# Kernel optimization log

Hardware: AMD Instinct MI355X
Metric: run time of the kernel (lower is better)

The kernel has to match this reference:

```python
"""Hybrid bidirectional encoder layer applied to two request groups with shared weights.
Per layer: RMSNorm -> one combined input projection whose columns are split between two parallel
head groups (A: chunked spatial-gating MLP, B: mixture of dilated sliding-window attentions with ALiBi,
combined by softmax denominators) -> per-group RMSNorm -> concat -> one output projection -> residual;
RMSNorm -> 4-head cross-attention into 256 memory tokens -> residual;
RMSNorm -> gated MLP with centred depthwise conv (width 3) -> residual. Final RMSNorm.
Inputs: x_prompt (BATCH,SEQ,D_MODEL), x_sample (DEC_BATCH,DEC_SEQ,D_MODEL),
mem_prompt (BATCH,N_MEM,D_MODEL), mem_sample (DEC_BATCH,N_MEM,D_MODEL), per-layer weights stacked on a leading DEPTH axis.
Outputs: (y_prompt (BATCH,SEQ,D_MODEL), y_sample (DEC_BATCH,DEC_SEQ,D_MODEL)).
"""
import jax, jax.numpy as jnp
from jax import lax


D_MODEL = 4096
BATCH = 1
SEQ = 16384
DEPTH = 1
DEC_BATCH = 8
DEC_SEQ = 2048

HEAD_DIM = 128
A_HEADS = 16
A_WIDTH = A_HEADS * HEAD_DIM
CHUNK = 128
B_HEADS = 16
B_WIDTH = B_HEADS * HEAD_DIM
DILATION_PATTERNS = ((128, 1), (512, 4), (2048, 16))
MIX_WIDTH = A_WIDTH + B_WIDTH
IN_WIDTH = 2 * A_WIDTH + 3 * B_WIDTH
N_MEM = 256
X_HEADS = 4
X_WIDTH = X_HEADS * HEAD_DIM
D_FF = 11008
CONV_WIDTH = 3
EPS = 1e-6
NEG = -1e30


def rmsnorm(x, g):
    xf = x.astype(jnp.float32)
    y = xf * lax.rsqrt(jnp.mean(xf * xf, axis=-1, keepdims=True) + EPS)
    return (y * g.astype(jnp.float32)).astype(x.dtype)


def layernorm(x, g, b):
    xf = x.astype(jnp.float32)
    mu = jnp.mean(xf, axis=-1, keepdims=True)
    var = jnp.mean(jnp.square(xf - mu), axis=-1, keepdims=True)
    y = (xf - mu) * lax.rsqrt(var + EPS)
    return (y * g.astype(jnp.float32) + b.astype(jnp.float32)).astype(x.dtype)


def alibi_slopes(n_heads):
    return jnp.exp2(-8.0 * jnp.arange(1, n_heads + 1, dtype=jnp.float32) / n_heads)


def spatial_gating(z, ln_g, ln_b, w_s, b_s):
    u, v = jnp.split(z, 2, axis=-1)
    v = layernorm(v, ln_g, ln_b)
    B, S, _ = v.shape
    v = v.reshape(B, S // CHUNK, CHUNK, A_HEADS, HEAD_DIM)
    mixed = jnp.einsum('gts,bcsge->bctge', w_s, v) + b_s.T[None, None, :, :, None]
    return u * mixed.reshape(B, S, A_WIDTH)


def dilated_window_attention(q, k, v, slopes, window, dilation):
    B, S, H, E = q.shape
    half = (window // 2) // dilation
    blk = half
    unit = dilation * blk
    Sp = -(-S // unit) * unit
    nb = Sp // unit
    pad = ((0, 0), (0, Sp - S), (0, 0), (0, 0))

    def to_blocks(a):
        return jnp.pad(a, pad).reshape(B, nb, blk, dilation, H, E)

    def with_neighbours(a):
        ap = jnp.pad(a, ((0, 0), (1, 1)) + ((0, 0),) * (a.ndim - 2))
        return jnp.concatenate([ap[:, :-2], ap[:, 1:-1], ap[:, 2:]], axis=2)

    qb = to_blocks(q).astype(jnp.float32)
    kb = with_neighbours(to_blocks(k)).astype(jnp.float32)
    vb = with_neighbours(to_blocks(v)).astype(jnp.float32)
    valid = (jnp.arange(Sp) < S).reshape(1, nb, blk, dilation)
    kvalid = with_neighbours(valid)

    s = jnp.einsum('bnirhe,bnjrhe->bnrhij', qb, kb) * (HEAD_DIM ** -0.5)
    dist = jnp.abs(jnp.arange(3 * blk)[None, :] - blk - jnp.arange(blk)[:, None])
    bias = -slopes[:, None, None] * (dist * dilation).astype(jnp.float32)
    mask = (dist <= half)[None, None, None, None] & kvalid.transpose(0, 1, 3, 2)[:, :, :, None, None, :]
    s = jnp.where(mask, s + bias, NEG)
    m = jnp.max(s, axis=-1, keepdims=True)
    p = jnp.exp(s - m)
    den = jnp.sum(p, axis=-1, keepdims=True)
    o = jnp.einsum('bnrhij,bnjrhe->bnirhe', p / den, vb)
    lse = (m + jnp.log(den))[..., 0]
    o = o.reshape(B, Sp, H, E)[:, :S]
    lse = lse.transpose(0, 1, 4, 2, 3).reshape(B, Sp, H)[:, :S]
    return o, lse


def dilated_attention_mixture(q, k, v):
    slopes = alibi_slopes(B_HEADS)
    outs, lses = [], []
    for window, dilation in DILATION_PATTERNS:
        o, lse = dilated_window_attention(q, k, v, slopes, window, dilation)
        outs.append(o)
        lses.append(lse)
    w = jax.nn.softmax(jnp.stack(lses, axis=0), axis=0)
    o = jnp.einsum('pbsh,pbshe->bshe', w, jnp.stack(outs, axis=0))
    return o.astype(q.dtype)


def memory_cross_attention(h, mem, mem_g, w_xq, w_xkv, w_xo):
    B, S, _ = h.shape
    q = (h @ w_xq).reshape(B, S, X_HEADS, HEAD_DIM)
    kv = (rmsnorm(mem, mem_g) @ w_xkv).reshape(B, mem.shape[1], 2, X_HEADS, HEAD_DIM)
    k, v = kv[:, :, 0], kv[:, :, 1]
    s = jnp.einsum('bshe,bnhe->bhsn', q.astype(jnp.float32), k.astype(jnp.float32)) * (HEAD_DIM ** -0.5)
    p = jax.nn.softmax(s, axis=-1)
    o = jnp.einsum('bhsn,bnhe->bshe', p, v.astype(jnp.float32)).astype(h.dtype)
    return o.reshape(B, S, X_WIDTH) @ w_xo


def conv_gated_ffn(h, w_up, conv_w, conv_b, w_down):
    S = h.shape[1]
    z = h @ w_up
    r = CONV_WIDTH // 2
    zp = jnp.pad(z, ((0, 0), (r, r), (0, 0)))
    z = sum(zp[:, i:i + S] * conv_w[i] for i in range(CONV_WIDTH)) + conv_b
    gate, val = jnp.split(z, 2, axis=-1)
    return (jax.nn.silu(gate) * val) @ w_down


def encoder_layer(x, mem, norm_mix_g, w_in, sg_ln_g, sg_ln_b, sg_w, sg_b, grp_a_g, grp_b_g, w_out,
                  norm_x_g, mem_norm_g, w_xq, w_xkv, w_xo, norm_ffn_g, w_up, conv_w, conv_b, w_down):
    B, S, _ = x.shape
    h = rmsnorm(x, norm_mix_g)
    proj = h @ w_in
    za = proj[..., :2 * A_WIDTH]
    qkv = proj[..., 2 * A_WIDTH:].reshape(B, S, 3, B_HEADS, HEAD_DIM)
    a_out = spatial_gating(jax.nn.gelu(za), sg_ln_g, sg_ln_b, sg_w, sg_b)
    b_out = dilated_attention_mixture(qkv[:, :, 0], qkv[:, :, 1], qkv[:, :, 2]).reshape(B, S, B_WIDTH)
    mixed = jnp.concatenate([rmsnorm(a_out, grp_a_g), rmsnorm(b_out, grp_b_g)], axis=-1)
    x = x + mixed @ w_out
    x = x + memory_cross_attention(rmsnorm(x, norm_x_g), mem, mem_norm_g, w_xq, w_xkv, w_xo)
    x = x + conv_gated_ffn(rmsnorm(x, norm_ffn_g), w_up, conv_w, conv_b, w_down)
    return x


def setup_inputs(seed: int = 0) -> dict:
    key = jax.random.key(seed)
    ks = jax.random.split(key, 24)
    f32 = jnp.float32

    def nrm(k, shape, scale):
        return jax.random.normal(k, shape, f32) * scale

    def gain(k, shape):
        return 1.0 + 0.01 * jax.random.normal(k, shape, f32)

    L = DEPTH
    return {
        'x_prompt': nrm(ks[0], (BATCH, SEQ, D_MODEL), 1.0),
        'x_sample': nrm(ks[1], (DEC_BATCH, DEC_SEQ, D_MODEL), 1.0),
        'mem_prompt': nrm(ks[2], (BATCH, N_MEM, D_MODEL), 1.0),
        'mem_sample': nrm(ks[3], (DEC_BATCH, N_MEM, D_MODEL), 1.0),
        'norm_mix_g': gain(ks[4], (L, D_MODEL)),
        'w_in': nrm(ks[5], (L, D_MODEL, IN_WIDTH), D_MODEL ** -0.5),
        'sg_ln_g': gain(ks[6], (L, A_WIDTH)),
        'sg_ln_b': nrm(ks[7], (L, A_WIDTH), 0.01),
        'sg_w': nrm(ks[8], (L, A_HEADS, CHUNK, CHUNK), CHUNK ** -0.5),
        'sg_b': gain(ks[9], (L, A_HEADS, CHUNK)),
        'grp_a_g': gain(ks[10], (L, A_WIDTH)),
        'grp_b_g': gain(ks[11], (L, B_WIDTH)),
        'w_out': nrm(ks[12], (L, MIX_WIDTH, D_MODEL), MIX_WIDTH ** -0.5),
        'norm_x_g': gain(ks[13], (L, D_MODEL)),
        'mem_norm_g': gain(ks[14], (L, D_MODEL)),
        'w_xq': nrm(ks[15], (L, D_MODEL, X_WIDTH), D_MODEL ** -0.5),
        'w_xkv': nrm(ks[16], (L, D_MODEL, 2 * X_WIDTH), D_MODEL ** -0.5),
        'w_xo': nrm(ks[17], (L, X_WIDTH, D_MODEL), X_WIDTH ** -0.5),
        'norm_ffn_g': gain(ks[18], (L, D_MODEL)),
        'w_up': nrm(ks[19], (L, D_MODEL, 2 * D_FF), D_MODEL ** -0.5),
        'conv_w': nrm(ks[20], (L, CONV_WIDTH, 2 * D_FF), CONV_WIDTH ** -0.5),
        'conv_b': nrm(ks[21], (L, 2 * D_FF), 0.01),
        'w_down': nrm(ks[22], (L, D_FF, D_MODEL), D_FF ** -0.5),
        'final_g': gain(ks[23], (D_MODEL,)),
    }


def reference(x_prompt, x_sample, mem_prompt, mem_sample, norm_mix_g, w_in, sg_ln_g, sg_ln_b, sg_w, sg_b,
              grp_a_g, grp_b_g, w_out, norm_x_g, mem_norm_g, w_xq, w_xkv, w_xo, norm_ffn_g, w_up,
              conv_w, conv_b, w_down, final_g):
    layer_params = (norm_mix_g, w_in, sg_ln_g, sg_ln_b, sg_w, sg_b, grp_a_g, grp_b_g, w_out,
                    norm_x_g, mem_norm_g, w_xq, w_xkv, w_xo, norm_ffn_g, w_up, conv_w, conv_b, w_down)

    def run(x, mem):
        for l in range(DEPTH):
            x = encoder_layer(x, mem, *[p[l] for p in layer_params])
        return rmsnorm(x, final_g)

    y_prompt = run(x_prompt, mem_prompt)
    y_sample = run(x_sample, mem_sample)
    return (y_prompt, y_sample)
```

## Files before the change

kernel.hip:

```cpp
#include <hip/hip_runtime.h>
#include <cstdio>
#include <cstdint>
namespace pg8 {
#define PG8_LAS __attribute__((address_space(3)))
typedef unsigned short bf16_t;
typedef short bf16x8 __attribute__((ext_vector_type(8)));
typedef float f32x4 __attribute__((ext_vector_type(4)));
typedef unsigned u32x4 __attribute__((ext_vector_type(4)));
constexpr int BM = 256, BK = 64, HALF = 128, HTB = HALF * BK * 2  , STAGE_BYTES = 8 * HTB, NXCD = 8, WGM = 8;

__host__ __device__ __forceinline__ int lds_byte(int r, int c) { const int st = (r >> 4) * 2 + (c >> 5), rr = r & 15, cc = c & 31, ob = rr * 64 + cc * 2; return st * 1024 + (ob ^ (((ob >> 9) & 1) << 5)); }
__host__ __device__ __forceinline__ void stage_rc(int b, int& R, int& C) { const int st = b / 1024, sb = b % 1024, swz = sb ^ (((sb >> 9) & 1) << 5); R = (st >> 1) * 16 + swz / 64; C = (st & 1) * 32 + (swz % 64) / 2; }
__host__ __device__ __forceinline__ int perm32(int rho) { const int n = rho >> 4, i = rho & 15; return 8 * (i >> 2) + 4 * n + (i & 3); }

struct Unit { int pm, pn; };
struct Gemm { const bf16_t* A; const bf16_t* Bt; int M, N, K; };

struct StaticOrder {
    int nM, nN, nwg, G, c;
    __host__ __device__ void init(int M, int N, int G_, int c_) { nM = M / BM; nN = N / BM; nwg = nM * nN; G = G_; c = c_; }
    __host__ __device__ bool next(int i, Unit& u) const {
        const long L = (long)i * G + c; if (L >= nwg) return false;
        int wgid = (int)L; { const int q = nwg / NXCD, r = nwg % NXCD, xcd = wgid % NXCD, off = wgid / NXCD; wgid = (xcd < r ? xcd * (q + 1) : r * (q + 1) + (xcd - r) * q) + off; }
        const int nig = WGM * nN, gid = wgid / nig, fm = gid * WGM, gsz = (nM - fm) < WGM ? (nM - fm) : WGM;
        u.pm = fm + ((wgid % nig) % gsz); u.pn = (wgid % nig) / gsz; return true;
    }
    __device__ __forceinline__ void a_ready(const Unit&) const {}
    __device__ __forceinline__ void done(const Unit&) const {}
};

typedef float f32x2 __attribute__((ext_vector_type(2)));
typedef __bf16 bf16x2v __attribute__((ext_vector_type(2)));
__device__ __forceinline__ unsigned cvt_pk_bf16(float lo, float hi) { const f32x2 v = {lo, hi}; return __builtin_bit_cast(unsigned, __builtin_convertvector(v, bf16x2v)); }
__device__ __forceinline__ float gelu_tanh(float x) {
    const float t = x * (1.0f + 0.044715f * x * x) * (-2.3022082f);
    return x * __builtin_amdgcn_rcpf(1.0f + __builtin_amdgcn_exp2f(t));
}
struct EpiInProj {
    static constexpr bool PERM = true, AFTER_DRAIN = false;
    bf16_t* O; int ldc; float qscale;
    __device__ __forceinline__ void operator()(const f32x4 (&acc)[2][2][4][2], const Unit& u, int wr, int wc, int fr, int fq) const {
        const int row0 = u.pm * BM + wr * 64 + fr, col0 = u.pn * BM + wc * 32 + 8 * fq;
        const bool do_gelu = u.pn < 16; const float sc = (u.pn >= 16 && u.pn < 24) ? qscale : 1.0f;
#pragma unroll
        for (int ai = 0; ai < 2; ++ai)
#pragma unroll
            for (int m = 0; m < 4; ++m) { bf16_t* rowp = O + (size_t)(row0 + ai * HALF + m * 16) * ldc + col0;
#pragma unroll
                for (int bj = 0; bj < 2; ++bj) { f32x4 v0 = acc[ai][bj][m][0], v1 = acc[ai][bj][m][1];
                    if (do_gelu) {
#pragma unroll
                        for (int j = 0; j < 4; ++j) { v0[j] = gelu_tanh(v0[j]); v1[j] = gelu_tanh(v1[j]); } }
                    else { v0 = v0 * sc; v1 = v1 * sc; }
                    u32x4 w; w.x = cvt_pk_bf16(v0[0], v0[1]); w.y = cvt_pk_bf16(v0[2], v0[3]); w.z = cvt_pk_bf16(v1[0], v1[1]); w.w = cvt_pk_bf16(v1[2], v1[3]);
                    *(u32x4*)(rowp + bj * HALF) = w; } }
    }
};
struct EpiBf16S {
    static constexpr bool PERM = true, AFTER_DRAIN = false;
    bf16_t* O; int ldc; float scale0; const float* ssq;
    __device__ __forceinline__ void operator()(const f32x4 (&acc)[2][2][4][2], const Unit& u, int wr, int wc, int fr, int fq) const {
        const int row0 = u.pm * BM + wr * 64 + fr, col0 = u.pn * BM + wc * 32 + 8 * fq;
#pragma unroll
        for (int ai = 0; ai < 2; ++ai)
#pragma unroll
            for (int m = 0; m < 4; ++m) { bf16_t* rowp = O + (size_t)(row0 + ai * HALF + m * 16) * ldc + col0;
                const float scale = ssq ? scale0 * __builtin_amdgcn_rsqf(ssq[row0 + ai * HALF + m * 16] * (1.0f / 4096.0f) + 1e-6f) : scale0;
#pragma unroll
                for (int bj = 0; bj < 2; ++bj) { const f32x4 v0 = acc[ai][bj][m][0] * scale, v1 = acc[ai][bj][m][1] * scale;
                    u32x4 w; w.x = cvt_pk_bf16(v0[0], v0[1]); w.y = cvt_pk_bf16(v0[2], v0[3]); w.z = cvt_pk_bf16(v1[0], v1[1]); w.w = cvt_pk_bf16(v1[2], v1[3]);
// ... 411 lines not shown
    const float rstd = 1.0f / sqrtf(wave_sum(s) * (1.f / DM) + EPS);
    GAS v2u* o8 = (GAS v2u*)orow + lane;
#pragma unroll
    for (int j = 0; j < 16; ++j) { const f32x4 gg = gr[64 * j]; v2u w; w.x = pk2(v[j].x * rstd * gg.x, v[j].y * rstd * gg.y); w.y = pk2(v[j].z * rstd * gg.z, v[j].w * rstd * gg.w); o8[64 * j] = w; }
}
__device__ __forceinline__ void rms_row_inplace(float* xrow, const float* g, int lane) {
    GAS f32x4* xr = (GAS f32x4*)xrow + lane; const GAS f32x4* gr = (const GAS f32x4*)g + lane;
    f32x4 v[16]; float s = 0.f;
#pragma unroll
    for (int j = 0; j < 16; ++j) { v[j] = xr[64 * j]; s += (v[j].x * v[j].x + v[j].y * v[j].y) + (v[j].z * v[j].z + v[j].w * v[j].w); }
    const float rstd = 1.0f / sqrtf(wave_sum(s) * (1.f / DM) + EPS);
#pragma unroll
    for (int j = 0; j < 16; ++j) { const f32x4 gg = gr[64 * j]; xr[64 * j] = v[j] * rstd * gg; }
}

template <bool DIL>
__device__ __forceinline__ void attn_tile(f32x16 (&o)[4], float& m, float& l, const bf16x8 (&qf)[8], const bf16* kp, const bf16* vp, size_t vstride4, LAS unsigned char* img, float slope2d, int lane, int kt) {
    const int c = lane & 31, hi = lane >> 5;
    bf16x8 kf[8]; v4u vr[8];
#pragma unroll
    for (int ks = 0; ks < 8; ++ks) kf[ks] = *(const GAS bf16x8*)(kp + 16 * ks);
#pragma unroll
    for (int i = 0; i < 8; ++i) vr[i] = *(const GAS v4u*)(vp + (size_t)i * vstride4);
    f32x16 s;
#pragma unroll
    for (int i = 0; i < 16; ++i) s[i] = 0.f;
#pragma unroll
    for (int ks = 0; ks < 8; ++ks) s = __builtin_amdgcn_mfma_f32_32x32x16_bf16(kf[ks], qf[ks], s, 0, 0, 0);
    LAS unsigned char* wp = img + (lane >> 4) * IMG_PITCH + 16 * (lane & 15);
#pragma unroll
    for (int i = 0; i < 8; ++i) *(LAS v4u*)(wp + 4 * i * IMG_PITCH) = vr[i];
    if (DIL) {
        const int dbase = 32 * kt + 4 * hi - c;
#pragma unroll
        for (int i = 0; i < 16; ++i) { const int diff = dbase + crow(i, 0); const int adi = diff < 0 ? -diff : diff;
            const float v = s[i] - slope2d * (float)adi;
            s[i] = (adi <= 64) ? v : -1e30f; }
    }
    float mx = s[0];
#pragma unroll
    for (int i = 1; i < 16; ++i) mx = fmaxf(mx, s[i]);
    mx = half_swap_max(mx);
    const float mn = fmaxf(m, mx), alpha = __builtin_amdgcn_exp2f(m - mn);
    float ps = 0.f;
#pragma unroll
    for (int i = 0; i < 16; ++i) { s[i] = __builtin_amdgcn_exp2f(s[i] - mn); ps += s[i]; }
    ps = half_swap_sum(ps);
    l = l * alpha + ps; m = mn;
#pragma unroll
    for (int d = 0; d < 4; ++d)
#pragma unroll
        for (int i = 0; i < 16; ++i) o[d][i] *= alpha;
    v4u w0, w1;
    w0.x = pk2(s[0], s[1]); w0.y = pk2(s[2], s[3]); w0.z = pk2(s[4], s[5]); w0.w = pk2(s[6], s[7]);
    w1.x = pk2(s[8], s[9]); w1.y = pk2(s[10], s[11]); w1.z = pk2(s[12], s[13]); w1.w = pk2(s[14], s[15]);
    const bf16x8 pb0 = __builtin_bit_cast(bf16x8, w0), pb1 = __builtin_bit_cast(bf16x8, w1);
    const unsigned rb = (unsigned)(uintptr_t)img + (unsigned)((4 * hi + ((lane & 15) >> 2)) * IMG_PITCH + 32 * ((lane >> 4) & 1) + 8 * (lane & 3));
    LDS_WAIT(); SBAR();
#pragma unroll
    for (int s2 = 0; s2 < 2; ++s2) {
        s16x4 a[4][2];
#pragma unroll
        for (int d = 0; d < 4; ++d)
#pragma unroll
            for (int t = 0; t < 2; ++t) a[d][t] = tr_read(rb + (unsigned)((16 * s2 + 8 * t) * IMG_PITCH + 64 * d));
        LDS_WAIT(); SBAR();
#pragma unroll
        for (int d = 0; d < 4; ++d) o[d] = __builtin_amdgcn_mfma_f32_32x32x16_bf16(PK8(a[d][0], a[d][1]), s2 ? pb1 : pb0, o[d], 0, 0, 0);
    }
}

__device__ __forceinline__ void attn_store(const f32x16 (&o)[4], float l, bf16* orow, int hi) {
    const float inv = 1.0f / l;
#pragma unroll
    for (int d = 0; d < 4; ++d)
#pragma unroll
        for (int g4 = 0; g4 < 4; ++g4) { v2u w; w.x = pk2(o[d][4 * g4] * inv, o[d][4 * g4 + 1] * inv); w.y = pk2(o[d][4 * g4 + 2] * inv, o[d][4 * g4 + 3] * inv);
            *(GAS v2u*)(orow + 32 * d + 8 * g4 + 4 * hi) = w; }
}

struct Args { const float* in[24]; float* out; unsigned char* ws; int ph_lo, ph_hi; };
enum { I_XP = 0, I_XS, I_MEMP, I_MEMS, I_NMIXG, I_WIN, I_SGLNG, I_SGLNB, I_SGW, I_SGB, I_GAG, I_GBG, I_WOUT, I_NXG, I_MEMG, I_WXQ, I_WXKV, I_WXO, I_NFFNG, I_WUP, I_CONVW, I_CONVB, I_WDN, I_FING };

__global__ void __launch_bounds__(NWAVES * 64, 2) fwd_kernel(Args args) {
    extern __shared__ __attribute__((aligned(16))) unsigned char lds_raw[];
    LAS unsigned char* lds = (LAS unsigned char*)lds_raw;
    volatile LAS unsigned* MISC = (volatile LAS unsigned*)(lds + MISC_OFF);
    const int tid = threadIdx.x, lane = tid & 63, wave = __builtin_amdgcn_readfirstlane(tid >> 6);
    const int G = gridDim.x, gw = blockIdx.x * NWAVES + wave, NGW = G * NWAVES;
    unsigned char* ws = args.ws;
    gu32* ctl = (gu32*)(ws + WS_CTL);
    bf16* SGWB = (bf16*)(ws + WS_SGW);
    bf16* Win_t = (bf16*)(ws + WS_WIN); bf16* Wout_t = (bf16*)(ws + WS_WOUT); bf16* Wxq_t = (bf16*)(ws + WS_WXQ); bf16* Wxkv_t = (bf16*)(ws + WS_WXKV);
    bf16* Wxo_t = (bf16*)(ws + WS_WXO); bf16* Wup_t = (bf16*)(ws + WS_WUP); bf16* Wdn_t = (bf16*)(ws + WS_WDN);
    bf16* HN = (bf16*)(ws + WS_HN); bf16* PROJ = (bf16*)(ws + WS_PROJ); bf16* MEMN = (bf16*)(ws + WS_MEMN); bf16* KVX = (bf16*)(ws + WS_KVX);
    bf16* QX = (bf16*)(ws + WS_PROJ + PJ_QX); bf16* OX = (bf16*)(ws + WS_PROJ + PJ_OX); bf16* GB = (bf16*)(ws + WS_PROJ); float* EDGE = (float*)(ws + WS_EDGE);
    float* OUT = args.out;
    unsigned char* outb = (unsigned char*)args.out;
    float* LSE = (float*)(outb + OUT_LSE);
    bf16* H2 = (bf16*)(ws + WS_PROJ + PJ_H2);
    float* SSQ1 = (float*)(ws + WS_CTL) + CW_SSQ1; float* SSQ2 = (float*)(ws + WS_CTL) + CW_SSQ2; float* SSQ3 = (float*)(ws + WS_CTL) + CW_SSQ3;

    for (int u = tid; u < (LDS_BYTES - LDSCTL_OFF) / 4; u += NWAVES * 64) ((LAS unsigned*)(lds + LDSCTL_OFF))[u] = 0u;
    __syncthreads();
    XcdBarrier bar = xcd_barrier_post((unsigned*)(ctl + CW_BAR), MISC + 8);
#define GRID_BAR() xcd_barrier(bar)
    const int lo = args.ph_lo, hi_ph = args.ph_hi;
#ifdef PHMASK
#define IN(k) ((PHMASK >> (k)) & 1)
#else
// ... 15 lines not shown
            if (r < I_6) { p0_transpose_item<true>(args.in[I_WUP], DM, 2 * DFF, Wup_t, scr, r, lane); continue; } r -= I_6;
            p0_transpose_item(args.in[I_WDN], DFF, DM, Wdn_t, scr, r, lane);
        }
        for (int i = blockIdx.x * 512 + tid; i < NHEAD * 128 * 128 / 2; i += G * 512) { const float2 v = ((const float2*)args.in[I_SGW])[i]; ((unsigned*)SGWB)[i] = pk2(v.x, v.y); }
        for (int mrow = gw; mrow < MTOK; mrow += NGW) {
            const float* xr = mrow < MPROMPT ? args.in[I_XP] + (size_t)mrow * DM : args.in[I_XS] + (size_t)(mrow - MPROMPT) * DM;
            rms_row_to_bf16(xr, args.in[I_NMIXG], HN + (size_t)mrow * DM, lane); }
        for (int mrow = gw; mrow < NMEMROWS; mrow += NGW) {
            const float* xr = mrow < 256 ? args.in[I_MEMP] + (size_t)mrow * DM : args.in[I_MEMS] + (size_t)(mrow - 256) * DM;
            rms_row_to_bf16(xr, args.in[I_MEMG], MEMN + (size_t)mrow * DM, lane); }
        GRID_BAR();
    }

    if (IN(1)) {
        { pg8::Gemm g{HN, Win_t, MTOK, INW, DM}; pg8::StaticOrder S; S.init(MTOK, INW, G, (int)blockIdx.x);
          pg8::EpiInProj E{PROJ, INW, QSCALE};
          pg8::gemm_phase<pg8::EpiInProj, pg8::StaticOrder, true, true>(lds + RING_OFF, g, S, E); }
        { pg8::Gemm g{MEMN, Wxkv_t, NMEMROWS, 2 * XW, DM}; pg8::StaticOrder S; S.init(NMEMROWS, 2 * XW, G, (int)blockIdx.x);
          pg8::EpiBf16S E{KVX, 2 * XW, 1.0f, nullptr};
          pg8::gemm_phase<pg8::EpiBf16S, pg8::StaticOrder, true, true>(lds + RING_OFF, g, S, E); }
        GRID_BAR();
    }

    if (IN(2)) {
#ifndef NO_SG
        LAS float* stat_mean = (LAS float*)(lds + 81920); LAS float* stat_rstd = stat_mean + 128; LAS float* ssqL = stat_mean + 256;
        const float* lng = args.in[I_SGLNG]; const float* lnb = args.in[I_SGLNB]; const float* sgb = args.in[I_SGB]; const float* gag = args.in[I_GAG];
        for (int ck = blockIdx.x; ck < MTOK / 128; ck += G) {
            const int R0 = ck * 128;
#pragma unroll 4
            for (int rr = 0; rr < 16; ++rr) { const int srow = wave * 16 + rr; const GAS v4u* vp = (const GAS v4u*)(PROJ + (size_t)(R0 + srow) * INW + AWID) + lane;
                float x[32]; float sm = 0.f;
#pragma unroll
                for (int j = 0; j < 4; ++j) { const v4u w = vp[64 * j];
                    x[8 * j + 0] = bflo(w.x); x[8 * j + 1] = bfhi(w.x); x[8 * j + 2] = bflo(w.y); x[8 * j + 3] = bfhi(w.y); x[8 * j + 4] = bflo(w.z); x[8 * j + 5] = bfhi(w.z); x[8 * j + 6] = bflo(w.w); x[8 * j + 7] = bfhi(w.w); }
#pragma unroll
                for (int j = 0; j < 32; ++j) sm += x[j];
                const float mean = wave_sum(sm) * (1.f / AWID); float sq = 0.f;
#pragma unroll
                for (int j = 0; j < 32; ++j) { const float d = x[j] - mean; sq += d * d; }
                const float rstd = 1.0f / sqrtf(wave_sum(sq) * (1.f / AWID) + EPS);
                if (lane == 0) { stat_mean[srow] = mean; stat_rstd[srow] = rstd; } }
            __syncthreads();
            const int hh = wave >> 2, tb = wave & 3, c = lane & 31, hi = lane >> 5;
            float ssq = 0.f;
            for (int hp = 0; hp < 8; ++hp) {
                { const int ch32 = tid & 31, colbase = 256 * hp + 8 * ch32;
                  float gv[8], bv[8];
#pragma unroll
                  for (int j = 0; j < 8; ++j) { gv[j] = lng[colbase + j]; bv[j] = lnb[colbase + j]; }
                  LAS unsigned char* ib = lds + (ch32 >> 4) * (128 * IMG_PITCH) + 16 * (ch32 & 15);
#pragma unroll
                  for (int i = 0; i < 8; ++i) { const int srow = (tid >> 5) + 16 * i;
                      const v4u w = *(const GAS v4u*)(PROJ + (size_t)(R0 + srow) * INW + AWID + colbase);
                      const float mu = stat_mean[srow], rs = stat_rstd[srow];
                      v4u o;
                      o.x = pk2((bflo(w.x) - mu) * rs * gv[0] + bv[0], (bfhi(w.x) - mu) * rs * gv[1] + bv[1]);
                      o.y = pk2((bflo(w.y) - mu) * rs * gv[2] + bv[2], (bfhi(w.y) - mu) * rs * gv[3] + bv[3]);
                      o.z = pk2((bflo(w.z) - mu) * rs * gv[4] + bv[4], (bfhi(w.z) - mu) * rs * gv[5] + bv[5]);
                      o.w = pk2((bflo(w.w) - mu) * rs * gv[6] + bv[6], (bfhi(w.w) - mu) * rs * gv[7] + bv[7]);
                      *(LAS v4u*)(ib + srow * IMG_PITCH) = o; } }
                __syncthreads();
                { int lz = lane; asm volatile("" : "+v"(lz)); const int c = lz & 31, hi = lz >> 5;
                  const int g = 2 * hp + hh, t = 32 * tb + c;
                  bf16x8 wf[8];
                  const bf16* wrow = SGWB + ((size_t)(g * 128 + t)) * 128 + 8 * hi;
#pragma unroll
                  for (int ks = 0; ks < 8; ++ks) wf[ks] = *(const GAS bf16x8*)(wrow + 16 * ks);
                  f32x16 acc[4];
// ... 2 lines not shown
#pragma unroll
                      for (int i = 0; i < 16; ++i) acc[d][i] = 0.f;
                  const unsigned rb = (unsigned)(uintptr_t)(lds + hh * (128 * IMG_PITCH)) + (unsigned)((8 * hi + ((lz & 15) >> 2)) * IMG_PITCH + 32 * ((lz >> 4) & 1) + 8 * (lz & 3));
#pragma unroll
                  for (int ks = 0; ks < 8; ++ks) {
                      s16x4 a[4][2];
#pragma unroll
                      for (int d = 0; d < 4; ++d)
#pragma unroll
                          for (int tt = 0; tt < 2; ++tt) a[d][tt] = tr_read(rb + (unsigned)((16 * ks + 4 * tt) * IMG_PITCH + 64 * d));
                      LDS_WAIT(); SBAR();
#pragma unroll
                      for (int d = 0; d < 4; ++d) acc[d] = __builtin_amdgcn_mfma_f32_32x32x16_bf16(PK8(a[d][0], a[d][1]), wf[ks], acc[d], 0, 0, 0);
                  }
                  const float bs = sgb[g * 128 + t];
                  const bf16* urow = PROJ + (size_t)(R0 + t) * INW + g * 128 + 4 * hi;
                  bf16* orow = HN + (size_t)(R0 + t) * DM + g * 128 + 4 * hi;
#pragma unroll
                  for (int d = 0; d < 4; ++d)
#pragma unroll
                      for (int g4 = 0; g4 < 4; ++g4) { const v2u uu = *(const GAS v2u*)(urow + 32 * d + 8 * g4);
                          const float a0 = bflo(uu.x) * (acc[d][4 * g4] + bs), a1 = bfhi(uu.x) * (acc[d][4 * g4 + 1] + bs), a2 = bflo(uu.y) * (acc[d][4 * g4 + 2] + bs), a3 = bfhi(uu.y) * (acc[d][4 * g4 + 3] + bs);
                          ssq += (a0 * a0 + a1 * a1) + (a2 * a2 + a3 * a3);
                          v2u w; w.x = pk2(a0, a1); w.y = pk2(a2, a3); *(GAS v2u*)(orow + 32 * d + 8 * g4) = w; }
                }
                __syncthreads();
            }
            ssq = half_swap_sum(ssq);
            if (hi == 0) ssqL[hh * 128 + 32 * tb + c] = ssq;
            VM_WAIT();
            __syncthreads();
            { const int cc = tid & 255;
              float gg[8];
#pragma unroll
              for (int j = 0; j < 8; ++j) gg[j] = gag[8 * cc + j];
#pragma unroll 8
              for (int i = 0; i < 64; ++i) { const int t = (tid >> 8) + 2 * i; const float rs = 1.0f / sqrtf((ssqL[t] + ssqL[128 + t]) * (1.f / AWID) + EPS);
                  GAS v4u* p = (GAS v4u*)(HN + (size_t)(R0 + t) * DM + 8 * cc); const v4u w = *p; v4u o;
                  o.x = pk2(bflo(w.x) * rs * gg[0], bfhi(w.x) * rs * gg[1]); o.y = pk2(bflo(w.y) * rs * gg[2], bfhi(w.y) * rs * gg[3]);
                  o.z = pk2(bflo(w.z) * rs * gg[4], bfhi(w.z) * rs * gg[5]); o.w = pk2(bflo(w.w) * rs * gg[6], bfhi(w.w) * rs * gg[7]); *p = o; } }
            __syncthreads();
        }
#endif
#ifndef NO_DIL
        { LAS unsigned char* img = lds + wave * (32 * IMG_PITCH);
          const int c = lane & 31, hi = lane >> 5;
          constexpr int NITEM = 3 * NHEAD * (MTOK / 32);
          const int ipw = (NITEM + NGW - 1) / NGW; const int it0 = gw * ipw, it1 = (it0 + ipw < NITEM) ? it0 + ipw : NITEM;
          for (int it = it0; it < it1; ++it) {
              const int p = it / (NHEAD * 1024), rem = it % (NHEAD * 1024), h = rem / 1024, tbk = rem % 1024;
              const int d = (p == 0) ? 1 : (p == 1 ? 4 : 16);
              int base, S, local;
              if (tbk < 512) { base = 0; S = MPROMPT; local = tbk; } else { base = MPROMPT + SEQ_S * ((tbk - 512) >> 6); S = SEQ_S; local = (tbk - 512) & 63; }
              const int nq = S / d, bpr = nq / 32, r = local / bpr, qb = local % bpr;
              const float slope2d = __builtin_amdgcn_exp2f(-0.5f * (float)(h + 1)) * LOG2E * (float)d;
              const size_t rowq = (size_t)(base + (32 * qb + c) * d + r);
              bf16x8 qf[8];
              { const bf16* qp = PROJ + rowq * INW + QOFF + h * HD + 8 * hi;
#pragma unroll
                for (int ks = 0; ks < 8; ++ks) qf[ks] = *(const GAS bf16x8*)(qp + 16 * ks); }
              f32x16 o[4];
#pragma unroll
              for (int dd = 0; dd < 4; ++dd)
#pragma unroll
                  for (int i = 0; i < 16; ++i) o[dd][i] = 0.f;
              float m = -1e30f, l = 0.f;
              const size_t vstride4 = (size_t)4 * d * INW;
#pragma unroll 1
              for (int j = 0; j < 5; ++j) { const int kt = (j & 1) ? -((j + 1) >> 1) : (j >> 1);
                  const int n0 = 32 * (qb + kt); if (n0 < 0 || n0 >= nq) continue;
                  const bf16* kp = PROJ + (size_t)(base + (n0 + c) * d + r) * INW + KOFF + h * HD + 8 * hi;
                  const bf16* vp = PROJ + (size_t)(base + (n0 + (lane >> 4)) * d + r) * INW + VOFF + h * HD + 8 * (lane & 15);
                  attn_tile<true>(o, m, l, qf, kp, vp, vstride4, img, slope2d, lane, kt); }
              attn_store(o, l, (bf16*)(outb + OUT_OP + (size_t)p * OP_STRIDE) + rowq * BWID + h * HD, hi);
              if (hi == 0) LSE[((size_t)p * MTOK + rowq) * NHEAD + h] = m + __builtin_amdgcn_logf(l);
          } }
#endif
        GRID_BAR();
    }

    if (IN(3)) {
        const float* gbg = args.in[I_GBG];
        for (int row = gw; row < MTOK; row += NGW) {
            const int h = lane >> 2;
            const float l0 = LSE[((size_t)0 * MTOK + row) * NHEAD + h], l1 = LSE[((size_t)1 * MTOK + row) * NHEAD + h], l2 = LSE[((size_t)2 * MTOK + row) * NHEAD + h];
            const float mx = fmaxf(l0, fmaxf(l1, l2));
            float w0 = __builtin_amdgcn_exp2f(l0 - mx), w1 = __builtin_amdgcn_exp2f(l1 - mx), w2 = __builtin_amdgcn_exp2f(l2 - mx);
            const float inv = 1.0f / (w0 + w1 + w2); w0 *= inv; w1 *= inv; w2 *= inv;
            float b[32];
#pragma unroll
// ... 20 lines not shown
    }

    if (IN(4)) {
        pg8::Gemm g{HN, Wout_t, MTOK, DM, DM}; pg8::StaticOrder S; S.init(MTOK, DM, G, (int)blockIdx.x);
        pg8::EpiResNorm E{args.in[I_XP], args.in[I_XS], MPROMPT / 256, OUT, DM, H2, args.in[I_NXG], SSQ1};
        pg8::gemm_phase<pg8::EpiResNorm, pg8::StaticOrder, true, true>(lds + RING_OFF, g, S, E);
        GRID_BAR();
    }
    if (IN(6)) {
        pg8::Gemm g{H2, Wxq_t, MTOK, XW, DM}; pg8::StaticOrder S; S.init(MTOK, XW, G, (int)blockIdx.x);
        pg8::EpiBf16S E{QX, XW, QSCALE, SSQ1};
        pg8::gemm_phase<pg8::EpiBf16S, pg8::StaticOrder, true, true>(lds + RING_OFF, g, S, E);
        GRID_BAR();
    }
    if (IN(7)) {
        LAS unsigned char* img = lds + wave * (32 * IMG_PITCH);
        const int c = lane & 31, hi = lane >> 5;
        constexpr int NITEM = XHEADS * (MTOK / 32);
        const int ipw = (NITEM + NGW - 1) / NGW; const int it0 = gw * ipw, it1 = (it0 + ipw < NITEM) ? it0 + ipw : NITEM;
        for (int it = it0; it < it1; ++it) {
            const int xh = it / 1024, tbk = it % 1024, R = 32 * tbk;
            const int mrow0 = (R < MPROMPT) ? 0 : 256 + 256 * ((R - MPROMPT) / SEQ_S);
            bf16x8 qf[8];
            { const bf16* qp = QX + (size_t)(R + c) * XW + xh * HD + 8 * hi;
#pragma unroll
              for (int ks = 0; ks < 8; ++ks) qf[ks] = *(const GAS bf16x8*)(qp + 16 * ks); }
            f32x16 o[4];
#pragma unroll
            for (int dd = 0; dd < 4; ++dd)
#pragma unroll
                for (int i = 0; i < 16; ++i) o[dd][i] = 0.f;
            float m = -1e30f, l = 0.f;
            for (int kt = 0; kt < 8; ++kt) {
                const bf16* kp = KVX + (size_t)(mrow0 + 32 * kt + c) * (2 * XW) + xh * HD + 8 * hi;
                const bf16* vp = KVX + (size_t)(mrow0 + 32 * kt + (lane >> 4)) * (2 * XW) + XW + xh * HD + 8 * (lane & 15);
                attn_tile<false>(o, m, l, qf, kp, vp, (size_t)4 * 2 * XW, img, 0.f, lane, 0);
            }
            attn_store(o, l, OX + (size_t)(R + c) * XW + xh * HD, hi);
        }
        GRID_BAR();
    }
    if (IN(8)) {
        pg8::Gemm g{OX, Wxo_t, MTOK, DM, XW}; pg8::StaticOrder S; S.init(MTOK, DM, G, (int)blockIdx.x);
        pg8::EpiResNorm E{OUT, OUT, 1 << 30, OUT, DM, HN, args.in[I_NFFNG], SSQ2};
        pg8::gemm_phase<pg8::EpiResNorm, pg8::StaticOrder, true, true>(lds + RING_OFF, g, S, E);
        GRID_BAR();
    }
    if (IN(10)) {
        const float* cw = args.in[I_CONVW]; const float* cb = args.in[I_CONVB];
        { pg8::Gemm g{HN, Wup_t, MTOK, 2 * DFF, DM}; pg8::StaticOrder S; S.init(MTOK, 2 * DFF, G, (int)blockIdx.x);
          pg8::EpiConvGate E{GB, SSQ2, cw, cb, EDGE, (LAS float*)(lds + XCH_OFF), DFF};
          pg8::gemm_phase<pg8::EpiConvGate, pg8::StaticOrder, true, true>(lds + RING_OFF, g, S, E); }
// ... 64 lines not shown
```

Baseline: 12.69 ms.

## Stage dilated and cross attention K/V via LDS DMA with head-major QKV layout

The input-projection epilogue now writes Q/K/V into a head-major buffer separate from the gating U/V columns. The dilated-window attention is restructured so each workgroup handles a run of query blocks that share K/V tiles. Those tiles are double-buffered in LDS through global_load_lds, so neighbouring query blocks reuse them instead of each wave reloading K/V from global memory. Cross-attention also prefetches V via LDS DMA and K via inline-asm loads one tile ahead, to overlap loads with MFMA work. The cost is more barriers, hand-tuned vmcnt waits that are fragile, and larger LDS use.

After: 12.37 ms. 1.03x faster.

```diff
diff --git a/kernel.hip b/kernel.hip
--- a/kernel.hip
+++ b/kernel.hip
@@ -38,14 +38,16 @@
 }
 struct EpiInProj {
     static constexpr bool PERM = true, AFTER_DRAIN = false;
-    bf16_t* O; int ldc; float qscale;
+    bf16_t* UV; bf16_t* QKV; int mtok; float qscale;
     __device__ __forceinline__ void operator()(const f32x4 (&acc)[2][2][4][2], const Unit& u, int wr, int wc, int fr, int fq) const {
-        const int row0 = u.pm * BM + wr * 64 + fr, col0 = u.pn * BM + wc * 32 + 8 * fq;
+        const int row0 = u.pm * BM + wr * 64 + fr;
         const bool do_gelu = u.pn < 16; const float sc = (u.pn >= 16 && u.pn < 24) ? qscale : 1.0f;
+        const int pitch = do_gelu ? 4096 : 128; const size_t bjstep = do_gelu ? (size_t)HALF : (size_t)mtok * 128;
+        bf16_t* O = do_gelu ? UV + u.pn * BM + wc * 32 + 8 * fq : QKV + (size_t)(2 * (u.pn - 16)) * mtok * 128 + wc * 32 + 8 * fq;
 #pragma unroll
         for (int ai = 0; ai < 2; ++ai)
 #pragma unroll
-            for (int m = 0; m < 4; ++m) { bf16_t* rowp = O + (size_t)(row0 + ai * HALF + m * 16) * ldc + col0;
+            for (int m = 0; m < 4; ++m) { bf16_t* rowp = O + (size_t)(row0 + ai * HALF + m * 16) * pitch;
 #pragma unroll
                 for (int bj = 0; bj < 2; ++bj) { f32x4 v0 = acc[ai][bj][m][0], v1 = acc[ai][bj][m][1];
                     if (do_gelu) {
@@ -53,7 +55,7 @@
                         for (int j = 0; j < 4; ++j) { v0[j] = gelu_tanh(v0[j]); v1[j] = gelu_tanh(v1[j]); } }
                     else { v0 = v0 * sc; v1 = v1 * sc; }
                     u32x4 w; w.x = cvt_pk_bf16(v0[0], v0[1]); w.y = cvt_pk_bf16(v0[2], v0[3]); w.z = cvt_pk_bf16(v1[0], v1[1]); w.w = cvt_pk_bf16(v1[2], v1[3]);
-                    *(u32x4*)(rowp + bj * HALF) = w; } }
+                    *(u32x4*)(rowp + bj * bjstep) = w; } }
     }
 };
 struct EpiBf16S {
@@ -495,28 +497,34 @@
     for (int j = 0; j < 16; ++j) { const f32x4 gg = gr[64 * j]; xr[64 * j] = v[j] * rstd * gg; }
 }
 
-template <bool DIL>
-__device__ __forceinline__ void attn_tile(f32x16 (&o)[4], float& m, float& l, const bf16x8 (&qf)[8], const bf16* kp, const bf16* vp, size_t vstride4, LAS unsigned char* img, float slope2d, int lane, int kt) {
+__device__ __forceinline__ void v_dma_issue(const bf16* vp, size_t vstride4, LAS unsigned char* buf) {
+#pragma unroll
+    for (int i = 0; i < 8; ++i) __builtin_amdgcn_global_load_lds((const unsigned*)(vp + (size_t)i * vstride4), (LAS unsigned*)(buf + i * 1024), 16, 0, 0);
+}
+__device__ __forceinline__ void k_load_issue(bf16x8 (&kf)[8], const bf16* kp) {
+#define KLD(i) asm volatile("global_load_dwordx4 %0, %1, off offset:" #i : "=v"(kf[(i) / 32]) : "v"(kp) : "memory")
+    KLD(0); KLD(32); KLD(64); KLD(96); KLD(128); KLD(160); KLD(192); KLD(224);
+#undef KLD
+}
+template <bool DIL, bool LAST>
+__device__ __forceinline__ void attn_tile(f32x16 (&o)[4], float& m, float& l, const bf16x8 (&qf)[8], bf16x8 (&kf)[8], const bf16* kp_next, unsigned vaddr, const unsigned (&xq)[4], float slope2d, int lane, int kt, bool valid) {
     const int c = lane & 31, hi = lane >> 5;
-    bf16x8 kf[8]; v4u vr[8];
-#pragma unroll
-    for (int ks = 0; ks < 8; ++ks) kf[ks] = *(const GAS bf16x8*)(kp + 16 * ks);
-#pragma unroll
-    for (int i = 0; i < 8; ++i) vr[i] = *(const GAS v4u*)(vp + (size_t)i * vstride4);
+    SBAR();
+    if (LAST) asm volatile("s_waitcnt vmcnt(0)" : "+v"(kf[0]), "+v"(kf[1]), "+v"(kf[2]), "+v"(kf[3]), "+v"(kf[4]), "+v"(kf[5]), "+v"(kf[6]), "+v"(kf[7]) :: "memory");
+    else asm volatile("s_waitcnt vmcnt(8)" : "+v"(kf[0]), "+v"(kf[1]), "+v"(kf[2]), "+v"(kf[3]), "+v"(kf[4]), "+v"(kf[5]), "+v"(kf[6]), "+v"(kf[7]) :: "memory");
     f32x16 s;
 #pragma unroll
     for (int i = 0; i < 16; ++i) s[i] = 0.f;
 #pragma unroll
     for (int ks = 0; ks < 8; ++ks) s = __builtin_amdgcn_mfma_f32_32x32x16_bf16(kf[ks], qf[ks], s, 0, 0, 0);
-    LAS unsigned char* wp = img + (lane >> 4) * IMG_PITCH + 16 * (lane & 15);
-#pragma unroll
-    for (int i = 0; i < 8; ++i) *(LAS v4u*)(wp + 4 * i * IMG_PITCH) = vr[i];
+    SBAR();
+    if (!LAST) { k_load_issue(kf, kp_next); SBAR(); }
     if (DIL) {
         const int dbase = 32 * kt + 4 * hi - c;
 #pragma unroll
         for (int i = 0; i < 16; ++i) { const int diff = dbase + crow(i, 0); const int adi = diff < 0 ? -diff : diff;
             const float v = s[i] - slope2d * (float)adi;
-            s[i] = (adi <= 64) ? v : -1e30f; }
+            s[i] = (adi <= 64 && valid) ? v : -1e30f; }
     }
     float mx = s[0];
 #pragma unroll
@@ -536,19 +544,70 @@
     w0.x = pk2(s[0], s[1]); w0.y = pk2(s[2], s[3]); w0.z = pk2(s[4], s[5]); w0.w = pk2(s[6], s[7]);
     w1.x = pk2(s[8], s[9]); w1.y = pk2(s[10], s[11]); w1.z = pk2(s[12], s[13]); w1.w = pk2(s[14], s[15]);
     const bf16x8 pb0 = __builtin_bit_cast(bf16x8, w0), pb1 = __builtin_bit_cast(bf16x8, w1);
-    const unsigned rb = (unsigned)(uintptr_t)img + (unsigned)((4 * hi + ((lane & 15) >> 2)) * IMG_PITCH + 32 * ((lane >> 4) & 1) + 8 * (lane & 3));
-    LDS_WAIT(); SBAR();
+    if (LAST) asm volatile("s_waitcnt vmcnt(0)" ::: "memory"); else asm volatile("s_waitcnt vmcnt(16)" ::: "memory");
+    SBAR();
 #pragma unroll
     for (int s2 = 0; s2 < 2; ++s2) {
         s16x4 a[4][2];
 #pragma unroll
         for (int d = 0; d < 4; ++d)
 #pragma unroll
-            for (int t = 0; t < 2; ++t) a[d][t] = tr_read(rb + (unsigned)((16 * s2 + 8 * t) * IMG_PITCH + 64 * d));
+            for (int t = 0; t < 2; ++t) a[d][t] = tr_read(vaddr + (unsigned)((4 * s2 + 2 * t) * 1024) + xq[d]);
         LDS_WAIT(); SBAR();
 #pragma unroll
         for (int d = 0; d < 4; ++d) o[d] = __builtin_amdgcn_mfma_f32_32x32x16_bf16(PK8(a[d][0], a[d][1]), s2 ? pb1 : pb0, o[d], 0, 0, 0);
     }
+    SBAR();
+}
+
+__device__ __forceinline__ void attn_tile_lds(f32x16 (&o)[4], float& m, float& l, const bf16x8 (&qf)[8], const LAS unsigned char* kbuf, unsigned vaddr, const unsigned (&xq)[4], float slope2d, int lane, int kt) {
+    const int c = lane & 31, hi = lane >> 5;
+    SBAR();
+    bf16x8 kf[8];
+    const LAS unsigned char* krow = kbuf + c * 256;
+#pragma unroll
+    for (int ks = 0; ks < 8; ++ks) kf[ks] = *(const LAS bf16x8*)(krow + 16 * ((2 * ks + hi) ^ (c & 15)));
+    f32x16 s;
+#pragma unroll
+    for (int i = 0; i < 16; ++i) s[i] = 0.f;
+#pragma unroll
+    for (int ks = 0; ks < 8; ++ks) s = __builtin_amdgcn_mfma_f32_32x32x16_bf16(kf[ks], qf[ks], s, 0, 0, 0);
+    { const int dbase = 32 * kt + 4 * hi - c;
+#pragma unroll
+      for (int i = 0; i < 16; ++i) { const int diff = dbase + crow(i, 0); const int adi = diff < 0 ? -diff : diff;
+          const float v = s[i] - slope2d * (float)adi;
+          s[i] = (adi <= 64) ? v : -1e30f; } }
+    float mx = s[0];
+#pragma unroll
+    for (int i = 1; i < 16; ++i) mx = fmaxf(mx, s[i]);
+    mx = half_swap_max(mx);
+    const float mn = fmaxf(m, mx), alpha = __builtin_amdgcn_exp2f(m - mn);
+    float ps = 0.f;
+#pragma unroll
+    for (int i = 0; i < 16; ++i) { s[i] = __builtin_amdgcn_exp2f(s[i] - mn); ps += s[i]; }
+    ps = half_swap_sum(ps);
+    l = l * alpha + ps; m = mn;
+#pragma unroll
+    for (int d = 0; d < 4; ++d)
+#pragma unroll
+        for (int i = 0; i < 16; ++i) o[d][i] *= alpha;
+    v4u w0, w1;
+    w0.x = pk2(s[0], s[1]); w0.y = pk2(s[2], s[3]); w0.z = pk2(s[4], s[5]); w0.w = pk2(s[6], s[7]);
+    w1.x = pk2(s[8], s[9]); w1.y = pk2(s[10], s[11]); w1.z = pk2(s[12], s[13]); w1.w = pk2(s[14], s[15]);
+    const bf16x8 pb0 = __builtin_bit_cast(bf16x8, w0), pb1 = __builtin_bit_cast(bf16x8, w1);
+    SBAR();
+#pragma unroll
+    for (int s2 = 0; s2 < 2; ++s2) {
+        s16x4 a[4][2];
+#pragma unroll
+        for (int d = 0; d < 4; ++d)
+#pragma unroll
+            for (int t = 0; t < 2; ++t) a[d][t] = tr_read(vaddr + (unsigned)((4 * s2 + 2 * t) * 1024) + xq[d]);
+        LDS_WAIT(); SBAR();
+#pragma unroll
+        for (int d = 0; d < 4; ++d) o[d] = __builtin_amdgcn_mfma_f32_32x32x16_bf16(PK8(a[d][0], a[d][1]), s2 ? pb1 : pb0, o[d], 0, 0, 0);
+    }
+    SBAR();
 }
 
 __device__ __forceinline__ void attn_store(const f32x16 (&o)[4], float l, bf16* orow, int hi) {
@@ -574,7 +633,8 @@
     bf16* SGWB = (bf16*)(ws + WS_SGW);
     bf16* Win_t = (bf16*)(ws + WS_WIN); bf16* Wout_t = (bf16*)(ws + WS_WOUT); bf16* Wxq_t = (bf16*)(ws + WS_WXQ); bf16* Wxkv_t = (bf16*)(ws + WS_WXKV);
     bf16* Wxo_t = (bf16*)(ws + WS_WXO); bf16* Wup_t = (bf16*)(ws + WS_WUP); bf16* Wdn_t = (bf16*)(ws + WS_WDN);
-    bf16* HN = (bf16*)(ws + WS_HN); bf16* PROJ = (bf16*)(ws + WS_PROJ); bf16* MEMN = (bf16*)(ws + WS_MEMN); bf16* KVX = (bf16*)(ws + WS_KVX);
+    bf16* HN = (bf16*)(ws + WS_HN); bf16* UVB = (bf16*)(ws + WS_PROJ); bf16* QKVB = (bf16*)(ws + WS_PROJ + 256 * MiB);
+    bf16* MEMN = (bf16*)(ws + WS_MEMN); bf16* KVX = (bf16*)(ws + WS_KVX);
     bf16* QX = (bf16*)(ws + WS_PROJ + PJ_QX); bf16* OX = (bf16*)(ws + WS_PROJ + PJ_OX); bf16* GB = (bf16*)(ws + WS_PROJ); float* EDGE = (float*)(ws + WS_EDGE);
     float* OUT = args.out;
     unsigned char* outb = (unsigned char*)args.out;
@@ -620,7 +680,7 @@
 
     if (IN(1)) {
         { pg8::Gemm g{HN, Win_t, MTOK, INW, DM}; pg8::StaticOrder S; S.init(MTOK, INW, G, (int)blockIdx.x);
-          pg8::EpiInProj E{PROJ, INW, QSCALE};
+          pg8::EpiInProj E{UVB, QKVB, MTOK, QSCALE};
           pg8::gemm_phase<pg8::EpiInProj, pg8::StaticOrder, true, true>(lds + RING_OFF, g, S, E); }
         { pg8::Gemm g{MEMN, Wxkv_t, NMEMROWS, 2 * XW, DM}; pg8::StaticOrder S; S.init(NMEMROWS, 2 * XW, G, (int)blockIdx.x);
           pg8::EpiBf16S E{KVX, 2 * XW, 1.0f, nullptr};
@@ -635,7 +695,7 @@
         for (int ck = blockIdx.x; ck < MTOK / 128; ck += G) {
             const int R0 = ck * 128;
 #pragma unroll 4
-            for (int rr = 0; rr < 16; ++rr) { const int srow = wave * 16 + rr; const GAS v4u* vp = (const GAS v4u*)(PROJ + (size_t)(R0 + srow) * INW + AWID) + lane;
+            for (int rr = 0; rr < 16; ++rr) { const int srow = wave * 16 + rr; const GAS v4u* vp = (const GAS v4u*)(UVB + (size_t)(R0 + srow) * 4096 + AWID) + lane;
                 float x[32]; float sm = 0.f;
 #pragma unroll
                 for (int j = 0; j < 4; ++j) { const v4u w = vp[64 * j];
@@ -658,7 +718,7 @@
                   LAS unsigned char* ib = lds + (ch32 >> 4) * (128 * IMG_PITCH) + 16 * (ch32 & 15);
 #pragma unroll
                   for (int i = 0; i < 8; ++i) { const int srow = (tid >> 5) + 16 * i;
-                      const v4u w = *(const GAS v4u*)(PROJ + (size_t)(R0 + srow) * INW + AWID + colbase);
+                      const v4u w = *(const GAS v4u*)(UVB + (size_t)(R0 + srow) * 4096 + AWID + colbase);
                       const float mu = stat_mean[srow], rs = stat_rstd[srow];
                       v4u o;
                       o.x = pk2((bflo(w.x) - mu) * rs * gv[0] + bv[0], (bfhi(w.x) - mu) * rs * gv[1] + bv[1]);
@@ -691,7 +751,7 @@
                       for (int d = 0; d < 4; ++d) acc[d] = __builtin_amdgcn_mfma_f32_32x32x16_bf16(PK8(a[d][0], a[d][1]), wf[ks], acc[d], 0, 0, 0);
                   }
                   const float bs = sgb[g * 128 + t];
-                  const bf16* urow = PROJ + (size_t)(R0 + t) * INW + g * 128 + 4 * hi;
+                  const bf16* urow = UVB + (size_t)(R0 + t) * 4096 + g * 128 + 4 * hi;
                   bf16* orow = HN + (size_t)(R0 + t) * DM + g * 128 + 4 * hi;
 #pragma unroll
                   for (int d = 0; d < 4; ++d)
@@ -720,37 +780,56 @@
         }
 #endif
 #ifndef NO_DIL
-        { LAS unsigned char* img = lds + wave * (32 * IMG_PITCH);
-          const int c = lane & 31, hi = lane >> 5;
-          constexpr int NITEM = 3 * NHEAD * (MTOK / 32);
-          const int ipw = (NITEM + NGW - 1) / NGW; const int it0 = gw * ipw, it1 = (it0 + ipw < NITEM) ? it0 + ipw : NITEM;
-          for (int it = it0; it < it1; ++it) {
-              const int p = it / (NHEAD * 1024), rem = it % (NHEAD * 1024), h = rem / 1024, tbk = rem % 1024;
+        { LAS unsigned char* kvb = lds;
+          const int c = lane & 31, hi = lane >> 5, q4 = (lane & 15) >> 2;
+          const int drow = 4 * wave + (lane >> 4);
+          const int kchunk = 8 * ((lane & 15) ^ (drow & 15)), vchunk = 8 * ((lane & 15) ^ ((drow & 3) << 2));
+          const unsigned vrd = (unsigned)(uintptr_t)kvb + 8192u + (unsigned)(hi * 1024 + q4 * 256 + 32 * ((lane >> 4) & 1) + 8 * (lane & 3));
+          unsigned xq[4];
+#pragma unroll
+          for (int dd = 0; dd < 4; ++dd) xq[dd] = (unsigned)(64 * (dd ^ q4));
+          constexpr int NRUN = 768 + 256 + 512 + 2048;
+          for (int R = blockIdx.x; R < NRUN; R += G) {
+              int p, h, base, S, r, qb0, L;
+              if (R < 768) { p = R >> 8; const int rem = R & 255; h = rem >> 4; const int k = rem & 15, d_ = (p == 0) ? 1 : (p == 1 ? 4 : 16), rpr = 16 / d_; base = 0; S = MPROMPT; r = k / rpr; qb0 = 32 * (k % rpr); L = 32; }
+              else if (R < 1024) { const int idx = R - 768; p = 0; h = idx >> 4; const int k = idx & 15; base = MPROMPT + SEQ_S * (k >> 1); S = SEQ_S; r = 0; qb0 = 32 * (k & 1); L = 32; }
+              else if (R < 1536) { const int idx = R - 1024; p = 1; h = idx >> 5; const int k = idx & 31; base = MPROMPT + SEQ_S * (k >> 2); S = SEQ_S; r = k & 3; qb0 = 0; L = 16; }
+              else { const int idx = R - 1536; p = 2; h = idx >> 7; const int k = idx & 127; base = MPROMPT + SEQ_S * (k >> 4); S = SEQ_S; r = k & 15; qb0 = 0; L = 4; }
               const int d = (p == 0) ? 1 : (p == 1 ? 4 : 16);
-              int base, S, local;
-              if (tbk < 512) { base = 0; S = MPROMPT; local = tbk; } else { base = MPROMPT + SEQ_S * ((tbk - 512) >> 6); S = SEQ_S; local = (tbk - 512) & 63; }
-              const int nq = S / d, bpr = nq / 32, r = local / bpr, qb = local % bpr;
+              const int nblk = (S / d) >> 5, Tlo = (qb0 - 2 > 0) ? qb0 - 2 : 0, Thi = (qb0 + L + 1 < nblk - 1) ? qb0 + L + 1 : nblk - 1;
               const float slope2d = __builtin_amdgcn_exp2f(-0.5f * (float)(h + 1)) * LOG2E * (float)d;
-              const size_t rowq = (size_t)(base + (32 * qb + c) * d + r);
-              bf16x8 qf[8];
-              { const bf16* qp = PROJ + rowq * INW + QOFF + h * HD + 8 * hi;
-#pragma unroll
-                for (int ks = 0; ks < 8; ++ks) qf[ks] = *(const GAS bf16x8*)(qp + 16 * ks); }
-              f32x16 o[4];
+              const bf16* Qh = QKVB + (size_t)(0 * NHEAD + h) * MTOK * HD; const bf16* Kh = QKVB + (size_t)(1 * NHEAD + h) * MTOK * HD; const bf16* Vh = QKVB + (size_t)(2 * NHEAD + h) * MTOK * HD;
+              bf16* OPp = (bf16*)(outb + OUT_OP + (size_t)p * OP_STRIDE);
+              int j = wave;
+              bf16x8 qf[8]; f32x16 o[4]; float m = -1e30f, l = 0.f;
+#pragma unroll
+              for (int ks = 0; ks < 8; ++ks) qf[ks] = (bf16x8){0, 0, 0, 0, 0, 0, 0, 0};
 #pragma unroll
               for (int dd = 0; dd < 4; ++dd)
 #pragma unroll
                   for (int i = 0; i < 16; ++i) o[dd][i] = 0.f;
-              float m = -1e30f, l = 0.f;
-              const size_t vstride4 = (size_t)4 * d * INW;
 #pragma unroll 1
-              for (int j = 0; j < 5; ++j) { const int kt = (j & 1) ? -((j + 1) >> 1) : (j >> 1);
-                  const int n0 = 32 * (qb + kt); if (n0 < 0 || n0 >= nq) continue;
-                  const bf16* kp = PROJ + (size_t)(base + (n0 + c) * d + r) * INW + KOFF + h * HD + 8 * hi;
-                  const bf16* vp = PROJ + (size_t)(base + (n0 + (lane >> 4)) * d + r) * INW + VOFF + h * HD + 8 * (lane & 15);
-                  attn_tile<true>(o, m, l, qf, kp, vp, vstride4, img, slope2d, lane, kt); }
-              attn_store(o, l, (bf16*)(outb + OUT_OP + (size_t)p * OP_STRIDE) + rowq * BWID + h * HD, hi);
-              if (hi == 0) LSE[((size_t)p * MTOK + rowq) * NHEAD + h] = m + __builtin_amdgcn_logf(l);
+              for (int T = Tlo - 1; T <= Thi + 1; ++T) {
+                  asm volatile("s_waitcnt vmcnt(0)" : "+v"(qf[0]), "+v"(qf[1]), "+v"(qf[2]), "+v"(qf[3]), "+v"(qf[4]), "+v"(qf[5]), "+v"(qf[6]), "+v"(qf[7]) :: "memory");
+                  __builtin_amdgcn_s_barrier(); asm volatile("" ::: "memory");
+                  if (T + 1 <= Thi) { LAS unsigned char* dst = kvb + ((T + 1) & 1) * 16384 + wave * 1024; const size_t grow = (size_t)(base + (32 * (T + 1) + drow) * d + r) * HD;
+                      __builtin_amdgcn_global_load_lds((const unsigned*)(Kh + grow + kchunk), (LAS unsigned*)dst, 16, 0, 0);
+                      __builtin_amdgcn_global_load_lds((const unsigned*)(Vh + grow + vchunk), (LAS unsigned*)(dst + 8192), 16, 0, 0); }
+                  if (j < L) {
+                      const int qb = qb0 + j, Tf = (qb - 2 > Tlo) ? qb - 2 : Tlo, Tl = (qb + 2 < Thi) ? qb + 2 : Thi;
+                      const size_t rowq = (size_t)(base + (32 * qb + c) * d + r);
+                      if (T == Tf - 1) { k_load_issue(qf, Qh + rowq * HD + 8 * hi);
+                          m = -1e30f; l = 0.f;
+#pragma unroll
+                          for (int dd = 0; dd < 4; ++dd)
+#pragma unroll
+                              for (int i = 0; i < 16; ++i) o[dd][i] = 0.f; }
+                      if (T >= Tf && T <= Tl) attn_tile_lds(o, m, l, qf, kvb + (T & 1) * 16384, vrd + (unsigned)((T & 1) * 16384), xq, slope2d, lane, T - qb);
+                      if (T == Tl + 1) { attn_store(o, l, OPp + rowq * BWID + h * HD, hi);
+                          if (hi == 0) LSE[((size_t)p * MTOK + rowq) * NHEAD + h] = m + __builtin_amdgcn_logf(l);
+                          j += 8; }
+                  }
+              }
           } }
 #endif
         GRID_BAR();
@@ -801,28 +880,37 @@
         GRID_BAR();
     }
     if (IN(7)) {
-        LAS unsigned char* img = lds + wave * (32 * IMG_PITCH);
-        const int c = lane & 31, hi = lane >> 5;
+        LAS unsigned char* vbuf = lds + wave * 16384;
+        const int c = lane & 31, hi = lane >> 5, q4 = (lane & 15) >> 2;
+        const unsigned rdb = (unsigned)(uintptr_t)vbuf + (unsigned)(hi * 1024 + q4 * 256 + 32 * ((lane >> 4) & 1) + 8 * (lane & 3));
+        unsigned xq[4];
+#pragma unroll
+        for (int dd = 0; dd < 4; ++dd) xq[dd] = (unsigned)(64 * (dd ^ q4));
+        const int vchunk = 8 * ((lane & 15) ^ (((lane >> 4) & 3) << 2));
         constexpr int NITEM = XHEADS * (MTOK / 32);
         const int ipw = (NITEM + NGW - 1) / NGW; const int it0 = gw * ipw, it1 = (it0 + ipw < NITEM) ? it0 + ipw : NITEM;
         for (int it = it0; it < it1; ++it) {
             const int xh = it / 1024, tbk = it % 1024, R = 32 * tbk;
             const int mrow0 = (R < MPROMPT) ? 0 : 256 + 256 * ((R - MPROMPT) / SEQ_S);
-            bf16x8 qf[8];
+            bf16x8 qf[8], kf[8];
             { const bf16* qp = QX + (size_t)(R + c) * XW + xh * HD + 8 * hi;
 #pragma unroll
               for (int ks = 0; ks < 8; ++ks) qf[ks] = *(const GAS bf16x8*)(qp + 16 * ks); }
+            asm volatile("" ::: "memory");
             f32x16 o[4];
 #pragma unroll
             for (int dd = 0; dd < 4; ++dd)
 #pragma unroll
                 for (int i = 0; i < 16; ++i) o[dd][i] = 0.f;
             float m = -1e30f, l = 0.f;
-            for (int kt = 0; kt < 8; ++kt) {
-                const bf16* kp = KVX + (size_t)(mrow0 + 32 * kt + c) * (2 * XW) + xh * HD + 8 * hi;
-                const bf16* vp = KVX + (size_t)(mrow0 + 32 * kt + (lane >> 4)) * (2 * XW) + XW + xh * HD + 8 * (lane & 15);
-                attn_tile<false>(o, m, l, qf, kp, vp, (size_t)4 * 2 * XW, img, 0.f, lane, 0);
-            }
+            const bf16* kbase = KVX + (size_t)(mrow0 + c) * (2 * XW) + xh * HD + 8 * hi;
+            const bf16* vbase = KVX + (size_t)(mrow0 + (lane >> 4)) * (2 * XW) + XW + xh * HD + vchunk;
+            v_dma_issue(vbase, (size_t)4 * 2 * XW, vbuf); asm volatile("" ::: "memory"); k_load_issue(kf, kbase); asm volatile("" ::: "memory");
+#pragma unroll 1
+            for (int kt = 0; kt < 7; ++kt) {
+                v_dma_issue(vbase + (size_t)(32 * (kt + 1)) * (2 * XW), (size_t)4 * 2 * XW, vbuf + ((kt + 1) & 1) * 8192); asm volatile("" ::: "memory");
+                attn_tile<false, false>(o, m, l, qf, kf, kbase + (size_t)(32 * (kt + 1)) * (2 * XW), rdb + (unsigned)((kt & 1) * 8192), xq, 0.f, lane, 0, true); }
+            attn_tile<false, true>(o, m, l, qf, kf, nullptr, rdb + 8192u, xq, 0.f, lane, 0, true);
             attn_store(o, l, OX + (size_t)(R + c) * XW + xh * HD, hi);
         }
         GRID_BAR();
```
